# Optimization experiments

Measured on AMD Instinct MI355X. Metric: run time of the kernel, lower is better.

The kernel has to match this reference:

```python
"""Hybrid bidirectional encoder trunk: DEPTH layers of parallel head-group token mixing
(differential attention | LongNet dilated sliding-window attention | 2-D neighbourhood attention)
followed by a gated conv-MLP, every sub-layer adaLN-modulated by a per-sequence vector c.

Inputs:  x (BATCH, SEQ, D_MODEL) float32, c (BATCH, D_MODEL) float32, plus per-layer parameters.
Output:  (BATCH, SEQ, D_MODEL) float32.
"""
import math
import jax, jax.numpy as jnp
from jax import lax
import numpy as np

D_MODEL = 1024
BATCH = 2
SEQ = 16384
DEPTH = 2

HEAD_DIM = 64
MIX_WIDTH = D_MODEL
N_HEADS_TOTAL = MIX_WIDTH // HEAD_DIM
N_HEADS_DIFF = N_HEADS_TOTAL // 4
N_HEADS_DIL = (N_HEADS_TOTAL - N_HEADS_DIFF) // 2
N_HEADS_NA = N_HEADS_TOTAL - N_HEADS_DIFF - N_HEADS_DIL
DIFF_QK_DIM = HEAD_DIM // 2
DIL_PATTERNS = ((128, 1), (512, 4), (2048, 16))
GRID_W = 64
NA_KH = 8
NA_KW = 16
D_FF = 2816
CONV_W = 3
ROPE_THETA = 10000.0
Q_BLOCK = 128
EPS = 1e-6
NEG = -1e30


def rms_norm(x, g):
    xf = x.astype(jnp.float32)
    y = xf * lax.rsqrt(jnp.mean(xf * xf, axis=-1, keepdims=True) + EPS)
    return y.astype(x.dtype) * g


def rope(x, pos):
    half = x.shape[-1] // 2
    inv = ROPE_THETA ** (-jnp.arange(half, dtype=jnp.float32) / half)
    ang = pos[..., None] * inv
    cos, sin = jnp.cos(ang), jnp.sin(ang)
    x1 = x[..., :half].astype(jnp.float32)
    x2 = x[..., half:].astype(jnp.float32)
    return jnp.concatenate([x1 * cos - x2 * sin, x2 * cos + x1 * sin], axis=-1).astype(x.dtype)


def diff_attention(q, k, v, diff_lambda, subln_g, layer_idx):
    B, H, S, _, DQK = q.shape
    DH = v.shape[-1]
    lam_init = 0.8 - 0.6 * math.exp(-0.3 * layer_idx)
    lq1, lk1, lq2, lk2 = diff_lambda[0], diff_lambda[1], diff_lambda[2], diff_lambda[3]
    lam = (jnp.exp(jnp.sum(lq1 * lk1).astype(jnp.float32))
           - jnp.exp(jnp.sum(lq2 * lk2).astype(jnp.float32)) + lam_init)
    scale = DQK ** -0.5
    n_blk = S // Q_BLOCK
    qb = q.reshape(B, H, n_blk, Q_BLOCK, 2, DQK).transpose(2, 0, 1, 3, 4, 5)

    def block(qi):
        s = jnp.einsum('bhqmd,bhkmd->bhmqk', qi, k).astype(jnp.float32) * scale
        p = jax.nn.softmax(s, axis=-1)
        a = p[:, :, 0] - lam * p[:, :, 1]
        return jnp.einsum('bhqk,bhkd->bhqd', a.astype(v.dtype), v)

    o = lax.map(block, qb)
    o = o.transpose(1, 2, 0, 3, 4).reshape(B, H, S, DH)
    return rms_norm(o, subln_g) * (1.0 - lam_init)


def banded_window_attention(q, k, v, r):
    lead = q.shape[:-2]
    L, DH = q.shape[-2:]
    n = -(-L // r)
    padl = [(0, 0)] * len(lead)
    qb = jnp.pad(q, padl + [(0, n * r - L), (0, 0)]).reshape(*lead, n, r, DH)

    def key_blocks(t):
        tp = jnp.pad(t, padl + [(r, (n + 1) * r - L), (0, 0)]).reshape(*lead, n + 2, r, DH)
        return jnp.concatenate([tp[..., :-2, :, :], tp[..., 1:-1, :, :], tp[..., 2:, :, :]], axis=-2)

    kb, vb = key_blocks(k), key_blocks(v)
    qi = jnp.arange(r)[:, None]
    kj = jnp.arange(3 * r)[None, :]
    key_pos = jnp.arange(n)[:, None, None] * r - r + kj
    mask = (kj >= qi) & (kj <= qi + 2 * r) & (key_pos >= 0) & (key_pos < L)
    s = jnp.einsum('...nqd,...nkd->...nqk', qb, kb).astype(jnp.float32) * (DH ** -0.5)
    s = jnp.where(mask, s, NEG)
    m = jnp.max(s, axis=-1, keepdims=True)
    p = jnp.exp(s - m)
    den = jnp.sum(p, axis=-1)
    o = jnp.einsum('...nqk,...nkd->...nqd', (p / den[..., None]).astype(v.dtype), vb)
    lse = m[..., 0] + jnp.log(den)
    return o.reshape(*lead, n * r, DH)[..., :L, :], lse.reshape(*lead, n * r)[..., :L]


def dilated_attention(q, k, v):
    B, H, S, DH = q.shape
    outs, lses = [], []
    for window, dil in DIL_PATTERNS:
        r = window // (2 * dil)
        L = S // dil

        def split(t):
            return t.reshape(B, H, L, dil, DH).transpose(0, 1, 3, 2, 4)

        o, lse = banded_window_attention(split(q), split(k), split(v), r)
        outs.append(o.transpose(0, 1, 3, 2, 4).reshape(B, H, S, DH))
        lses.append(lse.transpose(0, 1, 3, 2).reshape(B, H, S))
    w = jax.nn.softmax(jnp.stack(lses, axis=0), axis=0)
    out = jnp.sum(w[..., None] * jnp.stack(outs, axis=0).astype(jnp.float32), axis=0)
    return out.astype(q.dtype)


def neighborhood_attention(q, k, v, rpb):
    B, H, S, DH = q.shape
    rows = S // GRID_W
    kh = min(NA_KH, rows)
    kw = NA_KW
    qg = q.reshape(B, H, rows, GRID_W, DH)
    kg = k.reshape(B, H, rows, GRID_W, DH)
    vg = v.reshape(B, H, rows, GRID_W, DH)
    r = jnp.arange(rows)
    row_start = jnp.clip(r - kh // 2, 0, rows - kh)
    key_rows = row_start[:, None] + jnp.arange(kh)[None, :]
    kr = kg[:, :, key_rows]
    vr = vg[:, :, key_rows]
    col = jnp.arange(GRID_W)
    col_start = jnp.clip(col - kw // 2, 0, GRID_W - kw)
    col_mask = (col[None, :] >= col_start[:, None]) & (col[None, :] < col_start[:, None] + kw)
    dr = key_rows - r[:, None] + (NA_KH - 1)
    dc = jnp.clip(col[None, :] - col[:, None], -(kw - 1), kw - 1) + (NA_KW - 1)
    bias = rpb[:, dr[:, None, :, None], dc[None, :, None, :]]
    s = jnp.einsum('bhrqd,bhrjkd->bhrqjk', qg, kr).astype(jnp.float32) * (DH ** -0.5)
    s = s + bias[None].astype(jnp.float32)
    s = jnp.where(col_mask[:, None, :], s, NEG)
    p = jax.nn.softmax(s.reshape(B, H, rows, GRID_W, kh * GRID_W), axis=-1)
    o = jnp.einsum('bhrqn,bhrnd->bhrqd', p.astype(v.dtype), vr.reshape(B, H, rows, kh * GRID_W, DH))
    return o.reshape(B, H, S, DH)


def hybrid_mixer(h, w_in, diff_lambda, diff_subln, na_rpb, w_out, layer_idx):
    B, S, _ = h.shape
    proj = h @ w_in
    wa, wb, wc = N_HEADS_DIFF * HEAD_DIM, N_HEADS_DIL * HEAD_DIM, N_HEADS_NA * HEAD_DIM
    offs = np.cumsum([wa, wa, wa, wb, wb, wb, wc, wc, wc])[:-1].tolist()
    qa, ka, va, qb, kb, vb, qc, kc, vc = jnp.split(proj, offs, axis=-1)
    pos = jnp.arange(S, dtype=jnp.float32)

    def heads(t, n_h):
        return t.reshape(B, S, n_h, HEAD_DIM).transpose(0, 2, 1, 3)

    def diff_heads(t):
        return t.reshape(B, S, N_HEADS_DIFF, 2, DIFF_QK_DIM).transpose(0, 2, 1, 3, 4)

    def merge(o):
        return o.transpose(0, 2, 1, 3).reshape(B, S, -1)

    o_a = diff_attention(rope(diff_heads(qa), pos[:, None]), rope(diff_heads(ka), pos[:, None]),
                         heads(va, N_HEADS_DIFF), diff_lambda, diff_subln, layer_idx)
    o_b = dilated_attention(rope(heads(qb, N_HEADS_DIL), pos), rope(heads(kb, N_HEADS_DIL), pos),
                            heads(vb, N_HEADS_DIL))
    o_c = neighborhood_attention(heads(qc, N_HEADS_NA), heads(kc, N_HEADS_NA), heads(vc, N_HEADS_NA), na_rpb)
    o = jnp.concatenate([merge(o_a), merge(o_b), merge(o_c)], axis=-1)
    return o @ w_out


def conv_glu_ffn(h, w_up, conv_w, conv_b, w_down):
    S = h.shape[1]
    g, u = jnp.split(h @ w_up, 2, axis=-1)
    pad = CONV_W // 2
    gp = jnp.pad(g, ((0, 0), (pad, pad), (0, 0)))
    gc = conv_b
    for j in range(CONV_W):
        gc = gc + gp[:, j:j + S] * conv_w[j]
    return (jax.nn.silu(gc) * u) @ w_down


def setup_inputs(seed: int = 0) -> dict:
    key = jax.random.key(seed)
    ks = jax.random.split(key, 16)
    D = D_MODEL

    def nrm(k, shape, s):
        return jax.random.normal(k, shape, jnp.float32) * s

    return {
        "x": nrm(ks[0], (BATCH, SEQ, D), 1.0),
        "c": nrm(ks[1], (BATCH, D), 1.0),
        "w_ada": nrm(ks[2], (DEPTH, D, 6 * D), 0.5 * D ** -0.5),
        "b_ada": nrm(ks[3], (DEPTH, 6 * D), 0.02),
        "g_attn": 1.0 + nrm(ks[4], (DEPTH, D), 0.02),
        "w_in": nrm(ks[5], (DEPTH, D, 3 * MIX_WIDTH), D ** -0.5),
        "diff_lambda": nrm(ks[6], (DEPTH, 4, DIFF_QK_DIM), 0.1),
        "diff_subln": 1.0 + nrm(ks[7], (DEPTH, HEAD_DIM), 0.02),
        "na_rpb": nrm(ks[8], (DEPTH, N_HEADS_NA, 2 * NA_KH - 1, 2 * NA_KW - 1), 0.1),
        "w_out": nrm(ks[9], (DEPTH, MIX_WIDTH, D), MIX_WIDTH ** -0.5),
        "g_ffn": 1.0 + nrm(ks[10], (DEPTH, D), 0.02),
        "w_up": nrm(ks[11], (DEPTH, D, 2 * D_FF), D ** -0.5),
        "conv_w": nrm(ks[12], (DEPTH, CONV_W, D_FF), CONV_W ** -0.5),
        "conv_b": nrm(ks[13], (DEPTH, D_FF), 0.02),
        "w_down": nrm(ks[14], (DEPTH, D_FF, D), D_FF ** -0.5),
        "g_final": 1.0 + nrm(ks[15], (D,), 0.02),
    }


def reference(x, c, w_ada, b_ada, g_attn, w_in, diff_lambda, diff_subln, na_rpb, w_out,
              g_ffn, w_up, conv_w, conv_b, w_down, g_final):
    for l in range(DEPTH):
        mod = jax.nn.silu(c) @ w_ada[l] + b_ada[l]
        sh_a, sc_a, gt_a, sh_f, sc_f, gt_f = [m[:, None, :] for m in jnp.split(mod, 6, axis=-1)]
        h = rms_norm(x, g_attn[l]) * (1.0 + sc_a) + sh_a
        x = x + gt_a * hybrid_mixer(h, w_in[l], diff_lambda[l], diff_subln[l], na_rpb[l], w_out[l], l)
        h = rms_norm(x, g_ffn[l]) * (1.0 + sc_f) + sh_f
        x = x + gt_f * conv_glu_ffn(h, w_up[l], conv_w[l], conv_b[l], w_down[l])
    return rms_norm(x, g_final)
```

## Files before the change

### kernel.hip

```cpp
#include <hip/hip_runtime.h>
#include <hip/hip_cooperative_groups.h>
#include <cstdio>
#include <cstring>
namespace cg = cooperative_groups;

#ifndef COOP
#define COOP 1
#endif

#define DI __device__ __forceinline__
#define LAS __attribute__((address_space(3)))
typedef unsigned short u16;
using bf16x8 = __attribute__((ext_vector_type(8))) short;
using s16x4  = __attribute__((ext_vector_type(4))) short;
using f32x16 = __attribute__((ext_vector_type(16))) float;
using f32x4  = __attribute__((ext_vector_type(4))) float;
typedef __bf16 bf2_t __attribute__((ext_vector_type(2)));
typedef float f2_t __attribute__((ext_vector_type(2)));
#define MFMA32(a, b, c) __builtin_amdgcn_mfma_f32_32x32x16_bf16((a), (b), (c), 0, 0, 0)

constexpr int S = 16384, NTOK = 32768, DFF = 2816, NPROJ = 3072;
constexpr int NTHR = 512, NWAVE = 8;
constexpr float LOG2E = 1.4426950408889634f;
constexpr float QSCALE_DIFF = 0.25503486164919736f;
constexpr float QSCALE_64   = 0.18033688011112042f;
constexpr float NEGBIG = -1e30f;
constexpr int LDS_BYTES = 131072;

__device__ const float ROPE_INV16[16] = {
1.000000000e+00f, 5.623413324e-01f, 3.162277639e-01f, 1.778279394e-01f, 1.000000015e-01f, 5.623413250e-02f, 3.162277490e-02f, 1.778279431e-02f, 9.999999776e-03f, 5.623413250e-03f, 3.162277630e-03f, 1.778279431e-03f, 1.000000047e-03f, 5.623413017e-04f, 3.162277571e-04f, 1.778279402e-04f};
__device__ const float ROPE_INV32[32] = {
1.000000000e+00f, 7.498942018e-01f, 5.623413324e-01f, 4.216965139e-01f, 3.162277639e-01f, 2.371373773e-01f, 1.778279394e-01f, 1.333521456e-01f, 1.000000015e-01f, 7.498942316e-02f, 5.623413250e-02f, 4.216964915e-02f, 3.162277490e-02f, 2.371373773e-02f, 1.778279431e-02f, 1.333521400e-02f, 9.999999776e-03f, 7.498942316e-03f, 5.623413250e-03f, 4.216964822e-03f, 3.162277630e-03f, 2.371373819e-03f, 1.778279431e-03f, 1.333521446e-03f, 1.000000047e-03f, 7.498941850e-04f, 5.623413017e-04f, 4.216965172e-04f, 3.162277571e-04f, 2.371373703e-04f, 1.778279402e-04f, 1.333521504e-04f};

struct Params {
  const float *x, *c, *w_ada, *b_ada, *g_attn, *w_in, *diff_lambda, *diff_subln, *na_rpb, *w_out, *g_ffn, *w_up, *conv_w, *conv_b, *w_down, *g_final;
  float* out;
  u16 *wt_in, *wt_out, *wt_up, *wt_down;
  float* mod;
  unsigned* kmax;
  unsigned* bar;
  u16 *h, *o, *proj, *act, *odil;
  float* lse;
  float lam_init[2];
  int ph_lo, ph_hi;
};

typedef const __attribute__((address_space(4))) Params& KP;
DI const __attribute__((address_space(4))) Params* kp_fresh() {
  const __attribute__((address_space(4))) Params* q = (const __attribute__((address_space(4))) Params*)__builtin_amdgcn_kernarg_segment_ptr();
  asm volatile("" : "+s"(q));
  return q;
}
DI unsigned pack2(float a, float b) { f2_t v = {a, b}; return __builtin_bit_cast(unsigned, __builtin_convertvector(v, bf2_t)); }
DI float bf2f(u16 v) { return __uint_as_float(((unsigned)v) << 16); }
DI float bflo(unsigned v) { return __uint_as_float(v << 16); }
DI float bfhi(unsigned v) { return __uint_as_float(v & 0xffff0000u); }
DI int crow(int i, int hh) { return (i & 3) + 8 * (i >> 2) + 4 * hh; }
DI float exp2_hw(float x) { return __builtin_amdgcn_exp2f(x); }
DI int otid() { int t = threadIdx.x; asm volatile("" : "+v"(t)); return t; }


#define XB_TMO      128
#define XB_XCNT(j)  (256  + 64 * (j))
#define XB_XSUB(j)  (1280 + 64 * (j))
#define XB_XGEN(j)  (2304 + 64 * (j))
#define XB_TOP      3328
#define XB_TOPGEN   3392
#define XCD_BAR_WORDS 3456
#define XB_SPIN_CAP (1u << 21)
DI unsigned xb_ld(unsigned* p)              { return __hip_atomic_load(p, __ATOMIC_RELAXED, __HIP_MEMORY_SCOPE_AGENT); }
DI unsigned xb_add(unsigned* p, unsigned v) { return __hip_atomic_fetch_add(p, v, __ATOMIC_RELAXED, __HIP_MEMORY_SCOPE_AGENT); }
DI unsigned xb_xcc_id() { return (unsigned)__builtin_amdgcn_s_getreg((3 << 11) | 20) & 0xFu; }
#define XB_SPIN(cond, bar) do { unsigned _sp = 0; while (cond) { __builtin_amdgcn_s_sleep(1); \
    if ((++_sp & 255u) == 0u) { if (xb_ld(&(bar)[XB_TMO])) break; if (_sp > XB_SPIN_CAP) { atomicAdd(&(bar)[XB_TMO], 1u); break; } } } } while (0)
struct XcdBarrier { unsigned* bar; unsigned x; volatile LAS unsigned* st; };
DI XcdBarrier xcd_barrier_post(unsigned* bar, volatile LAS unsigned* st) {
  XcdBarrier b; b.bar = bar; b.x = xb_xcc_id(); b.st = st;
  if (threadIdx.x == 0) (void)xb_add(&bar[XB_XCNT(b.x)], 1u);
  return b;
}
DI void xcd_barrier_complete(unsigned* bar, unsigned x, unsigned& nloc, unsigned& nx) {
  const unsigned G = gridDim.x * gridDim.y * gridDim.z;
  unsigned sum, cnt, mine, sp = 0u;
  for (;;) {
    sum = 0u; cnt = 0u; mine = 0u;
#pragma unroll
    for (unsigned j = 0; j < 16; ++j) { const unsigned c = xb_ld(&bar[XB_XCNT(j)]); sum += c; cnt += (c > 0u) ? 1u : 0u; mine = (j == x) ? c : mine; }
    if (sum == G) break;
    __builtin_amdgcn_s_sleep(1);
    if ((++sp & 255u) == 0u) { if (xb_ld(&bar[XB_TMO])) break; if (sp > XB_SPIN_CAP) { atomicAdd(&bar[XB_TMO], 1u); break; } }
  }
  nloc = mine > 0u ? mine : 1u; nx = cnt > 0u ? cnt : 1u;
}
DI void xcd_barrier(const XcdBarrier& b) {
  asm volatile("s_waitcnt vmcnt(0)" ::: "memory");
  __syncthreads();
  if (threadIdx.x == 0) {
    unsigned* bar = b.bar;
    __builtin_amdgcn_s_waitcnt(0);
    unsigned nloc = b.st[0], nx = b.st[1];
    if (nloc == 0u) { xcd_barrier_complete(bar, b.x, nloc, nx); b.st[0] = nloc; b.st[1] = nx; }
    const unsigned old = xb_add(&bar[XB_XSUB(b.x)], 1u);
    const unsigned gen = old / nloc;
    if (old + 1u == (gen + 1u) * nloc) {
      __builtin_amdgcn_fence(__ATOMIC_RELEASE, "agent");
      asm volatile("s_waitcnt vmcnt(0)" ::: "memory");
      const unsigned og = xb_add(&bar[XB_TOP], 1u);
      const unsigned tg = og / nx;
      if (og + 1u == (tg + 1u) * nx) xb_add(&bar[XB_TOPGEN], 1u);
      else XB_SPIN(xb_ld(&bar[XB_TOPGEN]) == tg, bar);
      __builtin_amdgcn_fence(__ATOMIC_ACQUIRE, "agent");
      xb_add(&bar[XB_XGEN(b.x)], 1u);
      asm volatile("s_waitcnt vmcnt(0)" ::: "memory");
    } else {
      XB_SPIN(xb_ld(&bar[XB_XGEN(b.x)]) == gen, bar);
      __builtin_amdgcn_fence(__ATOMIC_ACQUIRE, "agent");
      asm volatile("s_waitcnt vmcnt(0)" ::: "memory");
    }
  }
  __syncthreads();
}

DI int wmap_in(int np) {
  if (np >= 768 && np < 1536) { const int hb = np & ~63, w = np & 63, g = w >> 5, n = (w >> 4) & 1, i = w & 15; return hb + 16 * g + i + 32 * n; }
// ... 146 lines not shown
#define PG8_SCHED __builtin_amdgcn_sched_barrier(0)
  Unit cur, nxt; int ui = 0;
  if (!SO.next(0, cur)) return;
  f32x4 acc[2][2][4][2];
#pragma unroll
  for (int a = 0; a < 2; ++a)
#pragma unroll
    for (int b = 0; b < 2; ++b)
#pragma unroll
      for (int m = 0; m < 4; ++m)
#pragma unroll
        for (int n = 0; n < 2; ++n) acc[a][b][m][n] = (f32x4){0.f, 0.f, 0.f, 0.f};
  bf16x8 At[4][2], B0[2][2], B1[2][2];
  const char* cA = (const char*)Aptr + AMap::tile_row0(cur.pm) * (long)rowB; const char* cB = (const char*)Btptr + (size_t)cur.pn * tstepB;
  PG8_STAGE(PG8_SB(0, 0), cB, voffB); PG8_STAGE(PG8_SA(0, 0), cA, voffA); PG8_STAGE(PG8_SB(0, 1), cB + hstepB, voffB); PG8_STAGE(PG8_SA(0, 1), cA + hstepA, voffA);
  if (wr == 1) PG8_BAR;
  PG8_WAIT_V(4); PG8_BAR;
  PG8_STAGE(PG8_SB(1, 0), cB + kstep, voffB); PG8_STAGE(PG8_SA(1, 0), cA + kstep, voffA); PG8_STAGE(PG8_SB(1, 1), cB + hstepB + kstep, voffB);
  PG8_WAIT_V(6); PG8_BAR;
  for (;;) {
    const bool has_next = SO.next(ui + 1, nxt);
    const char* nA = has_next ? (const char*)Aptr + AMap::tile_row0(nxt.pm) * (long)rowB : cA; const char* nB = has_next ? (const char*)Btptr + (size_t)nxt.pn * tstepB : cB;
    for (int t = 0; t < nt; t += 2) {
      const bool last = (t == nt - 2);
      const char* a1 = cA + (size_t)(t + 1) * kstep;
      const char* a2 = last ? nA : cA + (size_t)(t + 2) * kstep; const char* b2 = last ? nB : cB + (size_t)(t + 2) * kstep;
      const char* a3 = a2 + kstep; const char* b3 = b2 + kstep;
      PG8_LDB(B0, 0, 0); PG8_SCHED; PG8_LDA(At, 0, 0); PG8_STAGE(PG8_SA(1, 1), a1 + hstepA, voffA);
      PG8_WAIT_L(8); PG8_BAR; PG8_WAIT_L(0); PG8_MMA(0, 0, At, B0); PG8_BAR; PG8_SCHED;
      PG8_LDB(B1, 0, 1); PG8_STAGE(PG8_SB(0, 0), b2, voffB);
      PG8_BAR; PG8_WAIT_L(0); PG8_MMA(0, 1, At, B1); PG8_BAR;
      PG8_LDA(At, 0, 1); PG8_STAGE(PG8_SA(0, 0), a2, voffA);
      PG8_BAR; PG8_WAIT_L(0); PG8_MMA(1, 0, At, B0); PG8_BAR; PG8_SCHED;
      PG8_STAGE(PG8_SB(0, 1), b2 + hstepB, voffB);
      PG8_WAIT_V(6); PG8_BAR; PG8_MMA(1, 1, At, B1); PG8_BAR;
      PG8_LDB(B0, 1, 0); PG8_SCHED; PG8_LDA(At, 1, 0); PG8_STAGE(PG8_SA(0, 1), a2 + hstepA, voffA);
      PG8_WAIT_L(8); PG8_BAR; PG8_WAIT_L(0); PG8_MMA(0, 0, At, B0); PG8_BAR; PG8_SCHED;
      PG8_LDB(B1, 1, 1); PG8_STAGE(PG8_SB(1, 0), b3, voffB);
      PG8_BAR; PG8_WAIT_L(0); PG8_MMA(0, 1, At, B1); PG8_BAR;
      PG8_LDA(At, 1, 1); PG8_STAGE(PG8_SA(1, 0), a3, voffA);
      PG8_BAR; PG8_WAIT_L(0); PG8_MMA(1, 0, At, B0); PG8_BAR; PG8_SCHED;
      PG8_STAGE(PG8_SB(1, 1), b3 + hstepB, voffB);
      PG8_WAIT_V(6); PG8_BAR; PG8_MMA(1, 1, At, B1); PG8_BAR;
    }
    E(acc, cur, wr, wc, fr, fq);
    if (!has_next) break;
#pragma unroll
    for (int a = 0; a < 2; ++a)
#pragma unroll
      for (int b = 0; b < 2; ++b)
#pragma unroll
        for (int m = 0; m < 4; ++m)
#pragma unroll
          for (int n = 0; n < 2; ++n) acc[a][b][m][n] = (f32x4){0.f, 0.f, 0.f, 0.f};
    cur = nxt; cA = nA; cB = nB; ++ui;
  }
  PG8_WAIT_V(0);
  if (wr == 0) PG8_BAR;
  PG8_BAR;
#undef PG8_SA
#undef PG8_SB
#undef PG8_STAGE
#undef PG8_LDA
#undef PG8_LDB
#undef PG8_MMA
#undef PG8_WAIT_V
#undef PG8_WAIT_L
#undef PG8_BAR
#undef PG8_SCHED
}
}

DI void sincos_big(float ang, float& sn, float& cs) {
  const float c_hi = 1.591549367e-01f, c_lo = 6.420638243e-09f;
  const float rh = ang * c_hi;
  const float e = __builtin_fmaf(ang, c_hi, -rh);
  const float fr = rh - floorf(rh);
  const float rev = fr + (e + ang * c_lo);
  sn = __builtin_amdgcn_sinf(rev);
  cs = __builtin_amdgcn_cosf(rev);
}

struct EpiProj {
  u16* proj;
  DI void operator()(const f32x4 (&acc)[2][2][4][2], const pg8::Unit& u, int wr, int wc, int fr, int fq) const {
    const f32x4 i16 = *(const f32x4*)(ROPE_INV16 + 4 * fq);
    const f32x4 i32v = *(const f32x4*)(ROPE_INV32 + 16 * (wc & 1) + 4 * fq);
#pragma unroll
    for (int bj = 0; bj < 2; ++bj) {
      const int gcol0 = u.pn * 256 + bj * 128 + wc * 32;
      int mode; float scale = 1.f;
      if (gcol0 < 256) { mode = 1; scale = QSCALE_DIFF; }
      else if (gcol0 < 512) { mode = 1; }
      else if (gcol0 < 768) { mode = 0; }
      else if (gcol0 < 1152) { mode = 2; scale = QSCALE_64; }
      else if (gcol0 < 1536) { mode = 2; }
      else if (gcol0 < 1920) { mode = 0; }
      else if (gcol0 < 2304) { mode = 0; scale = QSCALE_64; }
      else { mode = 0; }
      f32x4 invv;
#pragma unroll
      for (int e = 0; e < 4; ++e) invv[e] = (mode == 1) ? i16[e] : i32v[e];
      int c1, c2;
      if (mode == 2) { const int hb = gcol0 & ~63, g = wc & 1; c1 = hb + 16 * g + 4 * fq; c2 = c1 + 32; }
      else { c1 = gcol0 + 4 * fq; c2 = c1 + 16; }
#pragma unroll
      for (int ai = 0; ai < 2; ++ai)
#pragma unroll
        for (int m = 0; m < 4; ++m) {
          const int row = u.pm * 256 + ai * 128 + wr * 64 + m * 16 + fr;
          f32x4 x1 = acc[ai][bj][m][0], x2 = acc[ai][bj][m][1];
          if (mode != 0) {
            const float pos = (float)(row & (S - 1));
#pragma unroll
            for (int e = 0; e < 4; ++e) {
              const float ang = __fmul_rn(pos, invv[e]);
              float sn, cs; sincos_big(ang, sn, cs);
              const float y1 = x1[e] * cs - x2[e] * sn, y2 = x2[e] * cs + x1[e] * sn;
              x1[e] = y1; x2[e] = y2;
            }
          }
          u16* dp = proj + (size_t)row * NPROJ;
          *(uint2*)(dp + c1) = make_uint2(pack2(x1[0] * scale, x1[1] * scale), pack2(x1[2] * scale, x1[3] * scale));
          *(uint2*)(dp + c2) = make_uint2(pack2(x2[0] * scale, x2[1] * scale), pack2(x2[2] * scale, x2[3] * scale));
        }
    }
  }
};

struct EpiResid {
  const float* xold; float* xnew; const float* gate;
  DI void operator()(const f32x4 (&acc)[2][2][4][2], const pg8::Unit& u, int wr, int wc, int fr, int fq) const {
    const int b = (u.pm * 256) >> 14;
    const int col0 = u.pn * 256 + wc * 32 + 4 * fq;
    f32x4 gv[2][2];
#pragma unroll
    for (int bj = 0; bj < 2; ++bj)
#pragma unroll
      for (int n = 0; n < 2; ++n) gv[bj][n] = *(const f32x4*)(gate + b * 6144 + col0 + bj * 128 + n * 16);
#pragma unroll
    for (int ai = 0; ai < 2; ++ai)
#pragma unroll
      for (int m = 0; m < 4; ++m) {
        const size_t off = (size_t)(u.pm * 256 + ai * 128 + wr * 64 + m * 16 + fr) * 1024 + col0;
        f32x4 xo[2][2];
#pragma unroll
        for (int bj = 0; bj < 2; ++bj)
#pragma unroll
          for (int n = 0; n < 2; ++n) xo[bj][n] = *(const f32x4*)(xold + off + bj * 128 + n * 16);
#pragma unroll
        for (int bj = 0; bj < 2; ++bj)
#pragma unroll
          for (int n = 0; n < 2; ++n) *(f32x4*)(xnew + off + bj * 128 + n * 16) = xo[bj][n] + gv[bj][n] * acc[ai][bj][m][n];
        asm volatile("" ::: "memory");
      }
  }
};

DI float dpp_ror1(float v)  { return __builtin_bit_cast(float, __builtin_amdgcn_update_dpp(0, __builtin_bit_cast(int, v), 0x121, 0xf, 0xf, false)); }
DI float dpp_ror15(float v) { return __builtin_bit_cast(float, __builtin_amdgcn_update_dpp(0, __builtin_bit_cast(int, v), 0x12F, 0xf, 0xf, false)); }
struct EpiUp {
  u16* act; const float* cw; const float* cb;
  DI void operator()(const f32x4 (&acc)[2][2][4][2], const pg8::Unit& u, int wr, int wc, int fr, int fq) const {
    const int b = u.pm / 67, ti = u.pm % 67;
#pragma unroll
    for (int n = 0; n < 2; ++n) {
      const int col = u.pn * 128 + wc * 32 + n * 16 + 4 * fq;
      const f32x4 w0 = *(const f32x4*)(cw + col), w1 = *(const f32x4*)(cw + DFF + col), w2 = *(const f32x4*)(cw + 2 * DFF + col), bb = *(const f32x4*)(cb + col);
#pragma unroll
      for (int ai = 0; ai < 2; ++ai) {
        const int tokb = 248 * ti - 1 + 62 * (2 * ai + wr);
        f32x4 g[4];
        if (tokb >= 0 && tokb + 63 < S) {
#pragma unroll
          for (int m = 0; m < 4; ++m) g[m] = acc[ai][0][m][n];
        } else {
#pragma unroll
          for (int m = 0; m < 4; ++m) {
            const int tok = tokb + 16 * m + fr;
            const bool ok = (tok >= 0) && (tok < S);
#pragma unroll
            for (int e = 0; e < 4; ++e) g[m][e] = ok ? acc[ai][0][m][n][e] : 0.f;
          }
        }
#pragma unroll
        for (int m = 0; m < 4; ++m) {
          const int q = 16 * m + fr, tok = tokb + q;
          f32x4 r;
#pragma unroll
          for (int e = 0; e < 4; ++e) {
            const float srcm = (fr == 15 && m > 0) ? g[m > 0 ? m - 1 : 0][e] : g[m][e];
            const float srcp = (fr == 0 && m < 3) ? g[m < 3 ? m + 1 : 3][e] : g[m][e];
            const float gm = dpp_ror1(srcm), gp = dpp_ror15(srcp);
            const float cv = bb[e] + w0[e] * gm + w1[e] * g[m][e] + w2[e] * gp;
            r[e] = cv * __builtin_amdgcn_rcpf(1.f + exp2_hw(-LOG2E * cv)) * acc[ai][1][m][n][e];
          }
          if (q >= 1 && q <= 62 && tok < S)
            *(uint2*)(act + (size_t)(b * S + tok) * DFF + col) = make_uint2(pack2(r[0], r[1]), pack2(r[2], r[3]));
        }
      }
    }
  }
};

constexpr int VROW = 96;
constexpr int VT_WAVE = 64 * VROW;
DI bf16x8 v_frag_tr(const u16* Vb, int kb0, int mb, int sp, int lane) {
// ... 196 lines not shown
  };
  auto lstore = [&](int buf) __attribute__((always_inline)) {
    *(uint4*)(Ks + buf * KS_BUF + key0 * KS_STRIDE + ch * 8) = kr;
    *(uint4*)(Vs + buf * VS_BUF + key0 * VROW + ch * 8) = vr;
  };
  gload(rs_lo, kr, vr); lstore(0);
  gload(rs_lo + 1, kr, vr); gload(rs_lo + 2, kr2, vr2);
  __syncthreads();
  for (int krow = rs_lo; krow <= rs_hi; ++krow) {
    const int buf = (krow - rs_lo) & 1;
    gload(krow + 3, kr3, vr3);
    if (krow >= my_rs && krow < my_rs + 8) {
      f32x16 Sc[2];
#pragma unroll
      for (int i = 0; i < 16; ++i) { Sc[0][i] = 0.f; Sc[1][i] = 0.f; }
#pragma unroll
      for (int s = 0; s < 4; ++s)
#pragma unroll
        for (int h2 = 0; h2 < 2; ++h2) {
          const bf16x8 kf = *(const bf16x8*)(Ks + buf * KS_BUF + (h2 * 32 + r) * KS_STRIDE + s * 16 + 8 * hh);
          Sc[h2] = MFMA32(kf, qf[s], Sc[h2]);
        }
      const float* rowp = rtab + RPB_PAD + (krow - rr + 7) * 31 + 15 + 4 * hh - qc;
      float sv[2][16];
#pragma unroll
      for (int h2 = 0; h2 < 2; ++h2)
#pragma unroll
        for (int i = 0; i < 16; ++i) {
          const int c = h2 * 32 + (i & 3) + 8 * (i >> 2);
          const bool valid = (unsigned)(vbase + c) < 16u;
          sv[h2][i] = valid ? (Sc[h2][i] + rowp[c]) : NEGBIG;
        }
      bf16x8 pk[2][2];
      local_softmax_step(sv, m_run, l_run, O, pk);
#pragma unroll
      for (int h2 = 0; h2 < 2; ++h2)
#pragma unroll
        for (int sp = 0; sp < 2; ++sp)
#pragma unroll
          for (int mb = 0; mb < 2; ++mb) {
            const bf16x8 vf = v_frag_tr(Vs + buf * VS_BUF, h2 * 32, mb, sp, lane);
            O[mb] = MFMA32(vf, pk[h2][sp], O[mb]);
          }
    }
    lstore(buf ^ 1);
    kr = kr2; vr = vr2; kr2 = kr3; vr2 = vr3;
    __syncthreads();
  }
  local_store_out(O, l_run, p.o + (size_t)(b * S + tq) * 1024 + 640 + head * 64, hh);
}

DI void kmax_item(KP p, int layer, int kidx) {
  const int tid = otid(); const int gid = kidx * NTHR + tid;
  const int row = gid >> 2, head = gid & 3, b = row >> 14;
  const uint4* kp = (const uint4*)(p.proj + (size_t)row * NPROJ + 256 + head * 64);
  float n0 = 0.f, n1 = 0.f;
#pragma unroll
  for (int c = 0; c < 8; ++c) {
    const uint4 v = kp[c];
    const unsigned e[4] = {v.x, v.y, v.z, v.w};
    float s = 0.f;
#pragma unroll
    for (int q = 0; q < 4; ++q) { const float a = bflo(e[q]), bq = bfhi(e[q]); s += a * a + bq * bq; }
    if (c >= 4) n1 += s; else n0 += s;
  }
#pragma unroll
  for (int o = 4; o <= 32; o <<= 1) { n0 = fmaxf(n0, __shfl_xor(n0, o)); n1 = fmaxf(n1, __shfl_xor(n1, o)); }
  if ((tid & 63) < 4) {
    unsigned* km = p.kmax + layer * 16 + (b * 4 + head) * 2;
    atomicMax(km, __float_as_uint(n0)); atomicMax(km + 1, __float_as_uint(n1));
  }
}

DI void phase_local(KP p, int layer, u16* sm) {
  constexpr int N_DIL = 2304, N_NA = 768, N_KM = 256;
  for (int it = blockIdx.x; it < N_DIL + N_NA + N_KM; it += gridDim.x) {
    __syncthreads();
    if (it < N_DIL) swin_attn_item(p, it, sm);
    else if (it < N_DIL + N_NA) na_attn_item(p, layer, it - N_DIL, sm);
    else kmax_item(p, layer, it - N_DIL - N_NA);
  }
}

DI void phase_diff(KP p, int layer, u16* sm) {
  combine_dil(p);
  const int tid = otid(), lane = tid & 63, w = __builtin_amdgcn_readfirstlane(tid >> 6), r = lane & 31, hh = lane >> 5;
  u16* Ks = sm; u16* Vs = sm + 2 * KS_BUF;
  float lam;
  {
    const float* dl = p.diff_lambda + layer * 128;
    float a = 0.f, c2 = 0.f;
    if (lane < 32) { a = dl[lane] * dl[32 + lane]; c2 = dl[64 + lane] * dl[96 + lane]; }
    a = wave_sum(a); c2 = wave_sum(c2);
    lam = __expf(a) - __expf(c2) + p.lam_init[layer];
  }
  const float lam_init = p.lam_init[layer];
  const float* sg = p.diff_subln + layer * 64;
  for (int it = blockIdx.x; it < 512; it += gridDim.x) {
    const int bh = it >> 6, qb = it & 63, b = bh >> 2, head = bh & 3;
    const u16* prow = p.proj + (size_t)b * S * NPROJ;
    const int tq = qb * 256 + w * 32 + r;
    bf16x8 qf[2][2];
    float qn[2];
#pragma unroll
    for (int m = 0; m < 2; ++m) {
      qn[m] = 0.f;
#pragma unroll
      for (int s = 0; s < 2; ++s) {
        qf[m][s] = *(const bf16x8*)(prow + (size_t)tq * NPROJ + head * 64 + m * 32 + s * 16 + 8 * hh);
#pragma unroll
        for (int j = 0; j < 8; ++j) { const float v = bf2f((u16)qf[m][s][j]); qn[m] += v * v; }
      }
      qn[m] += __shfl_xor(qn[m], 32);
    }
    float mbnd[2];
#pragma unroll
    for (int m = 0; m < 2; ++m) {
      const float km = __uint_as_float(p.kmax[layer * 16 + bh * 2 + m]);
      mbnd[m] = fmaxf(sqrtf(qn[m] * km) - 100.f, 0.f);
    }
    const bool noshift = __builtin_amdgcn_ballot_w64(mbnd[0] == 0.f && mbnd[1] == 0.f) == ~0ull;
    f32x16 O[2][2];
#pragma unroll
    for (int m = 0; m < 2; ++m)
#pragma unroll
      for (int mb = 0; mb < 2; ++mb)
#pragma unroll
        for (int i = 0; i < 16; ++i) O[m][mb][i] = 0.f;
    float lsum[2] = {0.f, 0.f};
    uint4 kr, vr, kr2, vr2, kr3, vr3;
    const int key0 = tid >> 3, ch = tid & 7;
    const u16* kg = prow + (size_t)key0 * NPROJ + 256 + head * 64 + ch * 8;
    auto gload = [&](int kt, uint4& kd, uint4& vd) __attribute__((always_inline)) {
      const u16* src = kg + (size_t)((kt & 255) * 64) * NPROJ;
      kd = *(const uint4*)src; vd = *(const uint4*)(src + 256);
    };
    auto lstore = [&](int buf) __attribute__((always_inline)) {
      *(uint4*)(Ks + buf * KS_BUF + key0 * KS_STRIDE + ch * 8) = kr;
      *(uint4*)(Vs + buf * VS_BUF + key0 * VROW + ch * 8) = vr;
    };
    gload(0, kr, vr); lstore(0);
    gload(1, kr, vr); gload(2, kr2, vr2);
    __syncthreads();
    if (w >= 4) __builtin_amdgcn_s_setprio(1);
    if (noshift) {
    for (int kt = 0; kt < 256; ++kt) {
      const int buf = kt & 1;
      gload(kt + 3, kr3, vr3);
#pragma unroll
      for (int sub = 0; sub < 2; ++sub) {
#pragma unroll
        for (int m = 0; m < 2; ++m) {
          f32x16 Sc;
#pragma unroll
          for (int i = 0; i < 16; ++i) Sc[i] = 0.f;
#pragma unroll
          for (int s = 0; s < 2; ++s) {
            const bf16x8 kf = *(const bf16x8*)(Ks + buf * KS_BUF + (sub * 32 + r) * KS_STRIDE + m * 32 + s * 16 + 8 * hh);
            Sc = MFMA32(kf, qf[m][s], Sc);
          }
          bf16x8 pk[2];
#pragma unroll
          for (int sp = 0; sp < 2; ++sp) {
            unsigned q4[4];
#pragma unroll
            for (int q = 0; q < 4; ++q) {
              const float p0 = exp2_hw(Sc[8 * sp + 2 * q]), p1 = exp2_hw(Sc[8 * sp + 2 * q + 1]);
              lsum[m] += p0; lsum[m] += p1;
              q4[q] = pack2(p0, p1);
            }
            pk[sp] = __builtin_bit_cast(bf16x8, make_uint4(q4[0], q4[1], q4[2], q4[3]));
          }
#pragma unroll
          for (int sp = 0; sp < 2; ++sp)
#pragma unroll
            for (int mb = 0; mb < 2; ++mb) {
              const bf16x8 vf = v_frag_tr(Vs + buf * VS_BUF, sub * 32, mb, sp, lane);
              O[m][mb] = MFMA32(vf, pk[sp], O[m][mb]);
            }
        }
        __builtin_amdgcn_sched_barrier(0);
      }
      lstore(buf ^ 1);
      kr = kr2; vr = vr2; kr2 = kr3; vr2 = vr3;
      __syncthreads();
    }
    } else {
    for (int kt = 0; kt < 256; ++kt) {
      const int buf = kt & 1;
      gload(kt + 3, kr3, vr3);
#pragma unroll
      for (int sub = 0; sub < 2; ++sub) {
#pragma unroll
        for (int m = 0; m < 2; ++m) {
          f32x16 Sc;
#pragma unroll
          for (int i = 0; i < 16; ++i) Sc[i] = 0.f;
#pragma unroll
          for (int s = 0; s < 2; ++s) {
            const bf16x8 kf = *(const bf16x8*)(Ks + buf * KS_BUF + (sub * 32 + r) * KS_STRIDE + m * 32 + s * 16 + 8 * hh);
            Sc = MFMA32(kf, qf[m][s], Sc);
          }
          bf16x8 pk[2];
#pragma unroll
          for (int sp = 0; sp < 2; ++sp) {
            unsigned q4[4];
#pragma unroll
            for (int q = 0; q < 4; ++q) {
              const float p0 = exp2_hw(Sc[8 * sp + 2 * q] - mbnd[m]), p1 = exp2_hw(Sc[8 * sp + 2 * q + 1] - mbnd[m]);
              lsum[m] += p0; lsum[m] += p1;
              q4[q] = pack2(p0, p1);
            }
            pk[sp] = __builtin_bit_cast(bf16x8, make_uint4(q4[0], q4[1], q4[2], q4[3]));
          }
#pragma unroll
          for (int sp = 0; sp < 2; ++sp)
#pragma unroll
            for (int mb = 0; mb < 2; ++mb) {
              const bf16x8 vf = v_frag_tr(Vs + buf * VS_BUF, sub * 32, mb, sp, lane);
              O[m][mb] = MFMA32(vf, pk[sp], O[m][mb]);
            }
        }
        __builtin_amdgcn_sched_barrier(0);
      }
      lstore(buf ^ 1);
      kr = kr2; vr = vr2; kr2 = kr3; vr2 = vr3;
      __syncthreads();
    }
    }
    __builtin_amdgcn_s_setprio(0);
    const float l0 = lsum[0] + __shfl_xor(lsum[0], 32);
    const float l1 = lsum[1] + __shfl_xor(lsum[1], 32);
    const float i0 = 1.f / l0, i1 = lam / l1;
    float ss = 0.f;
#pragma unroll
    for (int mb = 0; mb < 2; ++mb)
#pragma unroll
      for (int i = 0; i < 16; ++i) { const float v = O[0][mb][i] * i0 - O[1][mb][i] * i1; O[0][mb][i] = v; ss += v * v; }
    ss += __shfl_xor(ss, 32);
    const float inv = rsqrtf(ss * (1.f / 64.f) + 1e-6f) * (1.f - lam_init);
    u16* op = p.o + (size_t)(b * S + tq) * 1024 + head * 64;
#pragma unroll
    for (int mb = 0; mb < 2; ++mb)
#pragma unroll
      for (int g = 0; g < 4; ++g) {
        const int d = mb * 32 + 8 * g + 4 * hh;
        const float4 g4 = *(const float4*)(sg + d);
        *(uint2*)(op + d) = make_uint2(pack2(O[0][mb][4 * g] * inv * g4.x, O[0][mb][4 * g + 1] * inv * g4.y),
                                       pack2(O[0][mb][4 * g + 2] * inv * g4.z, O[0][mb][4 * g + 3] * inv * g4.w));
      }
  }
}

DI void phase_proj(KP p, int layer, LAS unsigned char* lds) {
  pg8::StaticOrder so; so.init(128, 12, gridDim.x, blockIdx.x);
  EpiProj e; e.proj = p.proj;
  pg8::gemm_phase<pg8::AMapPlain>(lds, p.h, p.wt_in + (size_t)layer * 3072 * 1024, 1024, so, e);
}
DI void phase_resid(const u16* A, int K, const u16* Bt, const float* xold, float* xnew, const float* gate, LAS unsigned char* lds) {
  pg8::StaticOrder so; so.init(128, 4, gridDim.x, blockIdx.x);
  EpiResid e; e.xold = xold; e.xnew = xnew; e.gate = gate;
  pg8::gemm_phase<pg8::AMapPlain>(lds, A, Bt, K, so, e);
}
DI void phase_up(KP p, int layer, LAS unsigned char* lds) {
  pg8::StaticOrder so; so.init(134, 22, gridDim.x, blockIdx.x);
  EpiUp e; e.act = p.act; e.cw = p.conv_w + (size_t)layer * 3 * DFF; e.cb = p.conv_b + (size_t)layer * DFF;
  pg8::gemm_phase<pg8::AMapHalo>(lds, p.h, p.wt_up + (size_t)layer * 5632 * 1024, 1024, so, e);
}

constexpr int N_PHASES = 18;

DI void run_phase(KP p, int ph, unsigned char* smraw) {
  u16* sm = (u16*)smraw;
  LAS unsigned char* lds = (LAS unsigned char*)smraw;
  if (ph == 0) { phase_prep(p, (float*)smraw); return; }
  if (ph == 17) { phase_norm<1>(p.out, p.g_final, nullptr, 0, 0, nullptr, p.out); return; }
  const int layer = (ph - 1) >> 3, sub = (ph - 1) & 7;
  const float* modl = p.mod + layer * 2 * 6144;
  const float* xcur = (layer == 0) ? p.x : p.out;
  switch (sub) {
    case 0: phase_norm<0>(xcur, p.g_attn + layer * 1024, modl, 0, 1024, p.h, nullptr); break;
    case 1: phase_proj(p, layer, lds); break;
    case 2: phase_local(p, layer, sm); break;
    case 3: phase_diff(p, layer, sm); break;
    case 4: phase_resid(p.o, 1024, p.wt_out + (size_t)layer * 1024 * 1024, xcur, p.out, modl + 2048, lds); break;
    case 5: phase_norm<0>(p.out, p.g_ffn + layer * 1024, modl, 3072, 4096, p.h, nullptr); break;
    case 6: phase_up(p, layer, lds); break;
    case 7: phase_resid(p.act, DFF, p.wt_down + (size_t)layer * 1024 * DFF, p.out, p.out, modl + 5120, lds); break;
  }
}

__global__ void __launch_bounds__(NTHR, 2) mega_kernel(Params p) {
  extern __shared__ __attribute__((aligned(16))) unsigned char smraw[];
#if COOP
  cg::grid_group grid = cg::this_grid();
  u16* sm = (u16*)smraw;
  LAS unsigned char* lds = (LAS unsigned char*)smraw;
  if (threadIdx.x == 0) *(uint4*)(smraw + LDS_BYTES) = make_uint4(0u, 0u, 0u, 0u);
  __syncthreads();
  const XcdBarrier xb = xcd_barrier_post(kp_fresh()->bar, (volatile LAS unsigned*)(smraw + LDS_BYTES));
  phase_prep(*kp_fresh(), (float*)smraw);
  grid.sync();
#pragma unroll 1
  for (int layer = 0; layer < 2; ++layer) {
    { KP q = *kp_fresh(); phase_norm<0>((layer == 0) ? q.x : q.out, q.g_attn + layer * 1024, q.mod + layer * 2 * 6144, 0, 1024, q.h, nullptr); } xcd_barrier(xb);
    phase_proj(*kp_fresh(), layer, lds); xcd_barrier(xb);
    phase_local(*kp_fresh(), layer, sm); xcd_barrier(xb);
    phase_diff(*kp_fresh(), layer, sm); xcd_barrier(xb);
    { KP q = *kp_fresh(); phase_resid(q.o, 1024, q.wt_out + (size_t)layer * 1024 * 1024, (layer == 0) ? q.x : q.out, q.out, q.mod + layer * 2 * 6144 + 2048, lds); } xcd_barrier(xb);
    { KP q = *kp_fresh(); phase_norm<0>(q.out, q.g_ffn + layer * 1024, q.mod + layer * 2 * 6144, 3072, 4096, q.h, nullptr); } xcd_barrier(xb);
    phase_up(*kp_fresh(), layer, lds); xcd_barrier(xb);
    { KP q = *kp_fresh(); phase_resid(q.act, DFF, q.wt_down + (size_t)layer * 1024 * DFF, q.out, q.out, q.mod + layer * 2 * 6144 + 5120, lds); } xcd_barrier(xb);
  }
  { KP q = *kp_fresh(); phase_norm<1>(q.out, q.g_final, nullptr, 0, 0, nullptr, q.out); }
#else
  { KP q = *kp_fresh(); for (int ph = q.ph_lo; ph < q.ph_hi; ++ph) run_phase(q, ph, smraw); }
#endif
}

extern "C" void kernel_launch(void* const* d_in, const int* in_sizes, int n_in, void* d_out, int out_size, void* d_ws, size_t ws_size, hipStream_t stream) {
  (void)in_sizes; (void)n_in; (void)out_size;
  Params p;
  memset(&p, 0, sizeof(p));
  p.x = (const float*)d_in[0]; p.c = (const float*)d_in[1]; p.w_ada = (const float*)d_in[2]; p.b_ada = (const float*)d_in[3];
  p.g_attn = (const float*)d_in[4]; p.w_in = (const float*)d_in[5]; p.diff_lambda = (const float*)d_in[6]; p.diff_subln = (const float*)d_in[7];
  p.na_rpb = (const float*)d_in[8]; p.w_out = (const float*)d_in[9]; p.g_ffn = (const float*)d_in[10]; p.w_up = (const float*)d_in[11];
  p.conv_w = (const float*)d_in[12]; p.conv_b = (const float*)d_in[13]; p.w_down = (const float*)d_in[14]; p.g_final = (const float*)d_in[15];
  p.out = (float*)d_out;
  char* ws = (char*)d_ws; size_t off = 0;
  auto take = [&](size_t bytes) { char* q = ws + off; off += (bytes + 255) & ~(size_t)255; return q; };
  p.wt_in = (u16*)take((size_t)2 * 3072 * 1024 * 2);
  p.wt_out = (u16*)take((size_t)2 * 1024 * 1024 * 2);
  p.wt_up = (u16*)take((size_t)2 * 5632 * 1024 * 2);
  p.wt_down = (u16*)take((size_t)2 * 1024 * 2816 * 2);
  p.mod = (float*)take((size_t)2 * 2 * 6144 * 4);
  p.kmax = (unsigned*)take(256);
  p.bar = (unsigned*)take((size_t)XCD_BAR_WORDS * 4);
  (void)take(4096);
  p.h = (u16*)take((size_t)NTOK * 1024 * 2);
  p.o = (u16*)take((size_t)NTOK * 1024 * 2);
  p.proj = (u16*)take((size_t)NTOK * NPROJ * 2);
  p.odil = (u16*)take((size_t)3 * NTOK * 384 * 2);
  p.lse = (float*)take((size_t)3 * NTOK * 6 * 4);
  p.act = p.proj;
  if (off > ws_size) { fprintf(stderr, "workspace too small: need %zu have %zu\n", off, ws_size); return; }
  p.lam_init[0] = 0.2f; p.lam_init[1] = 0.35550906759096934f;
  static int grid_blocks = 0;
  if (!grid_blocks) {
    int dev = 0, cus = 0, per_cu = 0;
    (void)hipGetDevice(&dev);
    (void)hipDeviceGetAttribute(&cus, hipDeviceAttributeMultiprocessorCount, dev);
    (void)hipFuncSetAttribute((const void*)mega_kernel, hipFuncAttributeMaxDynamicSharedMemorySize, LDS_BYTES + 16);
    (void)hipOccupancyMaxActiveBlocksPerMultiprocessor(&per_cu, mega_kernel, NTHR, LDS_BYTES + 16);
    if (per_cu > 1) per_cu = 1;
    if (per_cu < 1) per_cu = 1;
    grid_blocks = cus * per_cu;
  }
#if COOP
  p.ph_lo = 0; p.ph_hi = N_PHASES;
  (void)hipMemsetAsync(p.bar, 0, (size_t)XCD_BAR_WORDS * 4, stream);
  void* args[] = {&p};
  hipError_t e = hipLaunchCooperativeKernel((void*)mega_kernel, dim3(grid_blocks), dim3(NTHR), args, LDS_BYTES + 16, stream);
  if (e != hipSuccess) fprintf(stderr, "cooperative launch failed: %s (grid %d)\n", hipGetErrorString(e), grid_blocks);
#else
  for (int ph = 0; ph < N_PHASES; ++ph) {
    p.ph_lo = ph; p.ph_hi = ph + 1;
    hipLaunchKernelGGL(mega_kernel, dim3(grid_blocks), dim3(NTHR), LDS_BYTES + 16, stream, p);
  }
#endif
}
```

Baseline: 4.782 ms.

## Use FP8 PV matmul in differential attention with transposed FP8 V cache

The projection epilogue now also writes the differential-attention V heads as a transposed FP8 (e4m3) buffer. The diff-attention inner loop quantizes probabilities to bf8 and runs the PV product with scaled 32x32x64 f8f6f4 MFMAs. Row sums are computed with an extra MFMA against a ones matrix instead of scalar adds. This halves V bandwidth and LDS footprint and doubles MFMA K per instruction, and the max-shift bound is tightened from 100 to 15 so exponentials fit the FP8 range. The cost is a notable precision loss in attention weights and values, plus strided byte-wise scatter stores in the GEMM epilogue.

```diff
diff --git a/kernel.hip b/kernel.hip
--- a/kernel.hip
+++ b/kernel.hip
@@ -2,6 +2,7 @@
 #include <hip/hip_cooperative_groups.h>
 #include <cstdio>
 #include <cstring>
+#include <type_traits>
 namespace cg = cooperative_groups;
 
 #ifndef COOP
@@ -15,6 +16,7 @@
 using s16x4  = __attribute__((ext_vector_type(4))) short;
 using f32x16 = __attribute__((ext_vector_type(16))) float;
 using f32x4  = __attribute__((ext_vector_type(4))) float;
+typedef int v8i_t __attribute__((ext_vector_type(8)));
 typedef __bf16 bf2_t __attribute__((ext_vector_type(2)));
 typedef float f2_t __attribute__((ext_vector_type(2)));
 #define MFMA32(a, b, c) __builtin_amdgcn_mfma_f32_32x32x16_bf16((a), (b), (c), 0, 0, 0)
@@ -40,6 +42,7 @@
   unsigned* kmax;
   unsigned* bar;
   u16 *h, *o, *proj, *act, *odil;
+  unsigned char* vt8;
   float* lse;
   float lam_init[2];
   int ph_lo, ph_hi;
@@ -352,7 +355,7 @@
 }
 
 struct EpiProj {
-  u16* proj;
+  u16* proj; unsigned char* vt8;
   DI void operator()(const f32x4 (&acc)[2][2][4][2], const pg8::Unit& u, int wr, int wc, int fr, int fq) const {
     const f32x4 i16 = *(const f32x4*)(ROPE_INV16 + 4 * fq);
     const f32x4 i32v = *(const f32x4*)(ROPE_INV32 + 16 * (wc & 1) + 4 * fq);
@@ -393,6 +396,15 @@
           u16* dp = proj + (size_t)row * NPROJ;
           *(uint2*)(dp + c1) = make_uint2(pack2(x1[0] * scale, x1[1] * scale), pack2(x1[2] * scale, x1[3] * scale));
           *(uint2*)(dp + c2) = make_uint2(pack2(x2[0] * scale, x2[1] * scale), pack2(x2[2] * scale, x2[3] * scale));
+          if (gcol0 >= 512 && gcol0 < 768) {
+            const int hd = (gcol0 - 512) >> 6, d0 = (gcol0 & 63) + 4 * fq;
+            unsigned char* vp = vt8 + ((size_t)((row >> 14) * 4 + hd) * 64 + d0) * S + (row & (S - 1));
+            const int w1a = __builtin_amdgcn_cvt_pk_fp8_f32(x1[0], x1[1], 0, false), w1b = __builtin_amdgcn_cvt_pk_fp8_f32(x1[2], x1[3], 0, false);
+            const int w2a = __builtin_amdgcn_cvt_pk_fp8_f32(x2[0], x2[1], 0, false), w2b = __builtin_amdgcn_cvt_pk_fp8_f32(x2[2], x2[3], 0, false);
+            vp[0] = (unsigned char)(w1a & 0xff); vp[(size_t)S] = (unsigned char)((w1a >> 8) & 0xff); vp[(size_t)2 * S] = (unsigned char)(w1b & 0xff); vp[(size_t)3 * S] = (unsigned char)((w1b >> 8) & 0xff);
+            unsigned char* vq = vp + (size_t)16 * S;
+            vq[0] = (unsigned char)(w2a & 0xff); vq[(size_t)S] = (unsigned char)((w2a >> 8) & 0xff); vq[(size_t)2 * S] = (unsigned char)(w2b & 0xff); vq[(size_t)3 * S] = (unsigned char)((w2b >> 8) & 0xff);
+          }
         }
     }
   }
@@ -755,10 +767,12 @@
   }
 }
 
+constexpr int VL_STRIDE = 80;
+constexpr int VL_BUF = 64 * VL_STRIDE;
 DI void phase_diff(KP p, int layer, u16* sm) {
   combine_dil(p);
   const int tid = otid(), lane = tid & 63, w = __builtin_amdgcn_readfirstlane(tid >> 6), r = lane & 31, hh = lane >> 5;
-  u16* Ks = sm; u16* Vs = sm + 2 * KS_BUF;
+  u16* Ks = sm; unsigned char* Vl = (unsigned char*)(sm + 2 * KS_BUF);
   float lam;
   {
     const float* dl = p.diff_lambda + layer * 128;
@@ -790,7 +804,7 @@
 #pragma unroll
     for (int m = 0; m < 2; ++m) {
       const float km = __uint_as_float(p.kmax[layer * 16 + bh * 2 + m]);
-      mbnd[m] = fmaxf(sqrtf(qn[m] * km) - 100.f, 0.f);
+      mbnd[m] = fmaxf(sqrtf(qn[m] * km) - 15.f, 0.f);
     }
     const bool noshift = __builtin_amdgcn_ballot_w64(mbnd[0] == 0.f && mbnd[1] == 0.f) == ~0ull;
     f32x16 O[2][2];
@@ -800,110 +814,79 @@
       for (int mb = 0; mb < 2; ++mb)
 #pragma unroll
         for (int i = 0; i < 16; ++i) O[m][mb][i] = 0.f;
-    float lsum[2] = {0.f, 0.f};
-    uint4 kr, vr, kr2, vr2, kr3, vr3;
+    f32x16 L[2];
+#pragma unroll
+    for (int m = 0; m < 2; ++m)
+#pragma unroll
+      for (int i = 0; i < 16; ++i) L[m][i] = 0.f;
+    v8i_t ones8;
+#pragma unroll
+    for (int v = 0; v < 8; ++v) ones8[v] = 0x38383838;
+    uint4 kr, kr2, kr3; uint2 vr, vr2, vr3;
     const int key0 = tid >> 3, ch = tid & 7;
     const u16* kg = prow + (size_t)key0 * NPROJ + 256 + head * 64 + ch * 8;
-    auto gload = [&](int kt, uint4& kd, uint4& vd) __attribute__((always_inline)) {
-      const u16* src = kg + (size_t)((kt & 255) * 64) * NPROJ;
-      kd = *(const uint4*)src; vd = *(const uint4*)(src + 256);
+    const unsigned char* vg = p.vt8 + ((size_t)bh * 64 + key0) * S + ch * 8;
+    auto gload = [&](int kt, uint4& kd, uint2& vd) __attribute__((always_inline)) {
+      kd = *(const uint4*)(kg + (size_t)((kt & 255) * 64) * NPROJ);
+      vd = *(const uint2*)(vg + (kt & 255) * 64);
     };
     auto lstore = [&](int buf) __attribute__((always_inline)) {
       *(uint4*)(Ks + buf * KS_BUF + key0 * KS_STRIDE + ch * 8) = kr;
-      *(uint4*)(Vs + buf * VS_BUF + key0 * VROW + ch * 8) = vr;
+      unsigned char* vd = Vl + buf * VL_BUF + key0 * VL_STRIDE + 4 * ch;
+      *(unsigned*)vd = vr.x; *(unsigned*)(vd + 32) = vr.y;
     };
     gload(0, kr, vr); lstore(0);
     gload(1, kr, vr); gload(2, kr2, vr2);
     __syncthreads();
     if (w >= 4) __builtin_amdgcn_s_setprio(1);
-    if (noshift) {
-    for (int kt = 0; kt < 256; ++kt) {
-      const int buf = kt & 1;
-      gload(kt + 3, kr3, vr3);
-#pragma unroll
-      for (int sub = 0; sub < 2; ++sub) {
-#pragma unroll
-        for (int m = 0; m < 2; ++m) {
-          f32x16 Sc;
-#pragma unroll
-          for (int i = 0; i < 16; ++i) Sc[i] = 0.f;
-#pragma unroll
-          for (int s = 0; s < 2; ++s) {
-            const bf16x8 kf = *(const bf16x8*)(Ks + buf * KS_BUF + (sub * 32 + r) * KS_STRIDE + m * 32 + s * 16 + 8 * hh);
-            Sc = MFMA32(kf, qf[m][s], Sc);
+    auto tile_loop = [&](auto shifted) __attribute__((always_inline)) {
+      constexpr bool SH = decltype(shifted)::value;
+      for (int kt = 0; kt < 256; ++kt) {
+        const int buf = kt & 1;
+        gload(kt + 3, kr3, vr3);
+        f32x16 Sc[2][2];
+#pragma unroll
+        for (int sub = 0; sub < 2; ++sub)
+#pragma unroll
+          for (int m = 0; m < 2; ++m) {
+#pragma unroll
+            for (int i = 0; i < 16; ++i) Sc[sub][m][i] = 0.f;
+#pragma unroll
+            for (int s = 0; s < 2; ++s) {
+              const bf16x8 kf = *(const bf16x8*)(Ks + buf * KS_BUF + (sub * 32 + r) * KS_STRIDE + m * 32 + s * 16 + 8 * hh);
+              Sc[sub][m] = MFMA32(kf, qf[m][s], Sc[sub][m]);
+            }
           }
-          bf16x8 pk[2];
-#pragma unroll
-          for (int sp = 0; sp < 2; ++sp) {
-            unsigned q4[4];
-#pragma unroll
-            for (int q = 0; q < 4; ++q) {
-              const float p0 = exp2_hw(Sc[8 * sp + 2 * q]), p1 = exp2_hw(Sc[8 * sp + 2 * q + 1]);
-              lsum[m] += p0; lsum[m] += p1;
-              q4[q] = pack2(p0, p1);
+        v8i_t pf[2];
+#pragma unroll
+        for (int sub = 0; sub < 2; ++sub)
+#pragma unroll
+          for (int m = 0; m < 2; ++m)
+#pragma unroll
+            for (int g = 0; g < 4; ++g) {
+              float pv[4];
+#pragma unroll
+              for (int e = 0; e < 4; ++e) pv[e] = exp2_hw(SH ? (Sc[sub][m][4 * g + e] - mbnd[m]) : Sc[sub][m][4 * g + e]);
+              int wd = __builtin_amdgcn_cvt_pk_bf8_f32(pv[0], pv[1], 0, false);
+              wd = __builtin_amdgcn_cvt_pk_bf8_f32(pv[2], pv[3], wd, true);
+              pf[m][4 * sub + g] = wd;
             }
-            pk[sp] = __builtin_bit_cast(bf16x8, make_uint4(q4[0], q4[1], q4[2], q4[3]));
-          }
-#pragma unroll
-          for (int sp = 0; sp < 2; ++sp)
-#pragma unroll
-            for (int mb = 0; mb < 2; ++mb) {
-              const bf16x8 vf = v_frag_tr(Vs + buf * VS_BUF, sub * 32, mb, sp, lane);
-              O[m][mb] = MFMA32(vf, pk[sp], O[m][mb]);
-            }
+#pragma unroll
+        for (int mb = 0; mb < 2; ++mb) {
+          const v8i_t vf = *(const v8i_t*)(Vl + buf * VL_BUF + (mb * 32 + r) * VL_STRIDE + 32 * hh);
+          O[0][mb] = __builtin_amdgcn_mfma_scale_f32_32x32x64_f8f6f4(vf, pf[0], O[0][mb], 0, 1, 0, 0x7F7F7F7F, 0, 0x7F7F7F7F);
+          O[1][mb] = __builtin_amdgcn_mfma_scale_f32_32x32x64_f8f6f4(vf, pf[1], O[1][mb], 0, 1, 0, 0x7F7F7F7F, 0, 0x7F7F7F7F);
         }
-        __builtin_amdgcn_sched_barrier(0);
+        L[0] = __builtin_amdgcn_mfma_scale_f32_32x32x64_f8f6f4(ones8, pf[0], L[0], 0, 1, 0, 0x7F7F7F7F, 0, 0x7F7F7F7F);
+        L[1] = __builtin_amdgcn_mfma_scale_f32_32x32x64_f8f6f4(ones8, pf[1], L[1], 0, 1, 0, 0x7F7F7F7F, 0, 0x7F7F7F7F);
+        lstore(buf ^ 1);
+        kr = kr2; vr = vr2; kr2 = kr3; vr2 = vr3;
+        __syncthreads();
       }
-      lstore(buf ^ 1);
-      kr = kr2; vr = vr2; kr2 = kr3; vr2 = vr3;
-      __syncthreads();
-    }
-    } else {
-    for (int kt = 0; kt < 256; ++kt) {
-      const int buf = kt & 1;
-      gload(kt + 3, kr3, vr3);
-#pragma unroll
-      for (int sub = 0; sub < 2; ++sub) {
-#pragma unroll
-        for (int m = 0; m < 2; ++m) {
-          f32x16 Sc;
-#pragma unroll
-          for (int i = 0; i < 16; ++i) Sc[i] = 0.f;
-#pragma unroll
-          for (int s = 0; s < 2; ++s) {
-            const bf16x8 kf = *(const bf16x8*)(Ks + buf * KS_BUF + (sub * 32 + r) * KS_STRIDE + m * 32 + s * 16 + 8 * hh);
-            Sc = MFMA32(kf, qf[m][s], Sc);
-          }
-          bf16x8 pk[2];
-#pragma unroll
-          for (int sp = 0; sp < 2; ++sp) {
-            unsigned q4[4];
-#pragma unroll
-            for (int q = 0; q < 4; ++q) {
-              const float p0 = exp2_hw(Sc[8 * sp + 2 * q] - mbnd[m]), p1 = exp2_hw(Sc[8 * sp + 2 * q + 1] - mbnd[m]);
-              lsum[m] += p0; lsum[m] += p1;
-              q4[q] = pack2(p0, p1);
-            }
-            pk[sp] = __builtin_bit_cast(bf16x8, make_uint4(q4[0], q4[1], q4[2], q4[3]));
-          }
-#pragma unroll
-          for (int sp = 0; sp < 2; ++sp)
-#pragma unroll
-            for (int mb = 0; mb < 2; ++mb) {
-              const bf16x8 vf = v_frag_tr(Vs + buf * VS_BUF, sub * 32, mb, sp, lane);
-              O[m][mb] = MFMA32(vf, pk[sp], O[m][mb]);
-            }
-        }
-        __builtin_amdgcn_sched_barrier(0);
-      }
-      lstore(buf ^ 1);
-      kr = kr2; vr = vr2; kr2 = kr3; vr2 = vr3;
-      __syncthreads();
-    }
-    }
+    };
+    if (noshift) tile_loop(std::false_type{}); else tile_loop(std::true_type{});
     __builtin_amdgcn_s_setprio(0);
-    const float l0 = lsum[0] + __shfl_xor(lsum[0], 32);
-    const float l1 = lsum[1] + __shfl_xor(lsum[1], 32);
+    const float l0 = L[0][0], l1 = L[1][0];
     const float i0 = 1.f / l0, i1 = lam / l1;
     float ss = 0.f;
 #pragma unroll
@@ -927,7 +910,7 @@
 
 DI void phase_proj(KP p, int layer, LAS unsigned char* lds) {
   pg8::StaticOrder so; so.init(128, 12, gridDim.x, blockIdx.x);
-  EpiProj e; e.proj = p.proj;
+  EpiProj e; e.proj = p.proj; e.vt8 = p.vt8;
   pg8::gemm_phase<pg8::AMapPlain>(lds, p.h, p.wt_in + (size_t)layer * 3072 * 1024, 1024, so, e);
 }
 DI void phase_resid(const u16* A, int K, const u16* Bt, const float* xold, float* xnew, const float* gate, LAS unsigned char* lds) {
@@ -1015,6 +998,7 @@
   p.proj = (u16*)take((size_t)NTOK * NPROJ * 2);
   p.odil = (u16*)take((size_t)3 * NTOK * 384 * 2);
   p.lse = (float*)take((size_t)3 * NTOK * 6 * 4);
+  p.vt8 = (unsigned char*)take((size_t)2 * 4 * 64 * S);
   p.act = p.proj;
   if (off > ws_size) { fprintf(stderr, "workspace too small: need %zu have %zu\n", off, ws_size); return; }
   p.lam_init[0] = 0.2f; p.lam_init[1] = 0.35550906759096934f;
```

Result: no change. 4.725 ms (-1.2%).
